# Kernel tuning notes

Measured on AMD Instinct MI355X. Metric: run time of the kernel, lower is better.

The kernel has to match this reference:

```python
"""Hybrid YOCO-style decoder trunk: stick-breaking self-attention layers, then sliding-window GQA layers with attention sinks that share one K/V.

Inputs:  x (BATCH, SEQ, D_MODEL) float32 plus learned parameters (see setup_inputs).
Output:  (BATCH, SEQ, D_MODEL) float32.

Layers 0..N_A-1 : x += StickBreakingAttn(RMSNorm(x)); x += SqReLU-MLP(RMSNorm(x))
shared K/V      : K, V = RMSNorm(x) @ W_kv + b_kv, from the stream after the last A layer (incl. its MLP)
Layers N_A..    : x += SWA-GQA-with-sinks(RMSNorm(x); shared K, V; T5 relative bias); x += SqReLU-MLP(RMSNorm(x))
final RMSNorm.
"""
import math
import jax, jax.numpy as jnp
from jax import lax

D_MODEL = 1024
BATCH = 8
SEQ = 4096
DEPTH = 4

N_A_LAYERS = DEPTH // 2
N_B_LAYERS = DEPTH - N_A_LAYERS

HEAD_DIM = 64
SB_HEADS = D_MODEL // HEAD_DIM
SWA_Q_HEADS = D_MODEL // HEAD_DIM
SWA_KV_HEADS = SWA_Q_HEADS // 8
SWA_GROUP = SWA_Q_HEADS // SWA_KV_HEADS
WINDOW = 128
BLOCK = 128
D_FF = 4 * D_MODEL
NUM_BUCKETS = 32
MAX_EXACT = NUM_BUCKETS // 2
MAX_DISTANCE = 128
EPS = 1e-5
NEG_INF = -1e30


def rmsnorm(x, g):
    xf = x.astype(jnp.float32)
    y = xf * lax.rsqrt(jnp.mean(xf * xf, axis=-1, keepdims=True) + EPS)
    return (y * g.astype(jnp.float32)).astype(x.dtype)


def sq_relu_mlp(x, w_up, w_down):
    u = jax.nn.relu(x @ w_up)
    return (u * u) @ w_down


def stick_breaking_attention(x, w_qkv, w_o):
    """A[t,s] = beta_ts * prod_{s<j<t}(1-beta_tj), beta = sigmoid(q.k/sqrt(d)), s < t only; o_t = sum_s A[t,s] v_s."""
    b, s_len, _ = x.shape
    nb = s_len // BLOCK
    scale = 1.0 / math.sqrt(HEAD_DIM)
    q, k, v = jnp.split(x @ w_qkv, 3, axis=-1)
    q = q.reshape(b, nb, BLOCK, SB_HEADS, HEAD_DIM).transpose(1, 0, 3, 2, 4)
    k = k.reshape(b, s_len, SB_HEADS, HEAD_DIM).transpose(0, 2, 1, 3)
    v = v.reshape(b, s_len, SB_HEADS, HEAD_DIM).transpose(0, 2, 1, 3)
    key_pos = jnp.arange(s_len)

    def one_block(args):
        q_blk, blk = args
        z = jnp.einsum('bhqd,bhkd->bhqk', q_blk, k, preferred_element_type=jnp.float32) * scale
        q_pos = blk * BLOCK + jnp.arange(BLOCK)
        causal = key_pos[None, :] < q_pos[:, None]
        log_1m = jnp.where(causal, jax.nn.log_sigmoid(-z), 0.0)
        after = lax.cumsum(log_1m, axis=3, reverse=True) - log_1m
        w = jnp.where(causal, jnp.exp(jax.nn.log_sigmoid(z) + after), 0.0)
        return jnp.einsum('bhqk,bhkd->bhqd', w.astype(v.dtype), v)

    o = lax.map(one_block, (q, jnp.arange(nb)))
    o = o.transpose(1, 0, 3, 2, 4).reshape(b, s_len, SB_HEADS * HEAD_DIM)
    return o @ w_o


def t5_bucket(n):
    """Causal T5 bucketing of distance n = t - s >= 0 into NUM_BUCKETS log-spaced buckets."""
    nf = jnp.maximum(n, 1).astype(jnp.float32)
    large = MAX_EXACT + (jnp.log(nf / MAX_EXACT) / math.log(MAX_DISTANCE / MAX_EXACT)
                         * (NUM_BUCKETS - MAX_EXACT)).astype(jnp.int32)
    large = jnp.minimum(large, NUM_BUCKETS - 1)
    return jnp.where(n < MAX_EXACT, n, large)


def band_distance():
    qi = jnp.arange(BLOCK)[:, None]
    kj = jnp.arange(2 * BLOCK)[None, :]
    return qi + BLOCK - kj


def relative_bias_band(rel_bias):
    bucket = t5_bucket(jnp.maximum(band_distance(), 0))
    bias = rel_bias.astype(jnp.float32)[bucket]
    return bias.transpose(2, 0, 1).reshape(SWA_KV_HEADS, SWA_GROUP, BLOCK, 2 * BLOCK)


def band_valid(nb):
    dist = band_distance()
    key_pos = jnp.arange(nb)[:, None, None] * BLOCK - BLOCK + jnp.arange(2 * BLOCK)[None, None, :]
    return (dist >= 0) & (dist < WINDOW) & (key_pos >= 0)


def to_band(t):
    """(B,S,G,dh) -> (B,nb,2*BLOCK,G,dh): keys of previous and current block for each query block."""
    b, s_len, g, dh = t.shape
    nb = s_len // BLOCK
    prev = jnp.pad(t, ((0, 0), (BLOCK, 0), (0, 0), (0, 0)))[:, :s_len].reshape(b, nb, BLOCK, g, dh)
    cur = t.reshape(b, nb, BLOCK, g, dh)
    return jnp.concatenate([prev, cur], axis=2)


def shared_kv(h, kv_norm, w_kv, b_kv):
    b, s_len, _ = h.shape
    kv = rmsnorm(h, kv_norm) @ w_kv + b_kv
    k, v = jnp.split(kv, 2, axis=-1)
    k = k.reshape(b, s_len, SWA_KV_HEADS, HEAD_DIM)
    v = v.reshape(b, s_len, SWA_KV_HEADS, HEAD_DIM)
    return to_band(k), to_band(v)


def swa_sink_attention(x, k_band, v_band, w_q, b_q, sinks, w_o, b_o, bias_band, valid):
    """Sliding-window GQA; softmax over window keys plus one learned sink logit per head."""
    b, s_len, _ = x.shape
    nb = s_len // BLOCK
    scale = 1.0 / math.sqrt(HEAD_DIM)
    q = (x @ w_q + b_q).reshape(b, nb, BLOCK, SWA_KV_HEADS, SWA_GROUP, HEAD_DIM)
    s = jnp.einsum('bnqgrd,bnkgd->bngrqk', q, k_band, preferred_element_type=jnp.float32) * scale
    s = s + bias_band[None, None]
    s = jnp.where(valid[None, :, None, None], s, NEG_INF)
    sink = jnp.broadcast_to(sinks.astype(jnp.float32).reshape(SWA_KV_HEADS, SWA_GROUP, 1, 1),
                            s.shape[:-1] + (1,))
    p = jax.nn.softmax(jnp.concatenate([s, sink], axis=-1), axis=-1)[..., :-1]
    o = jnp.einsum('bngrqk,bnkgd->bnqgrd', p.astype(v_band.dtype), v_band)
    return o.reshape(b, s_len, SWA_Q_HEADS * HEAD_DIM) @ w_o + b_o


def setup_inputs(seed: int = 0) -> dict:
    key = jax.random.key(seed)
    ks = jax.random.split(key, 20)
    f32 = jnp.float32

    def nrm(k, shape, fan_in):
        return jax.random.normal(k, shape, f32) * fan_in ** -0.5

    def gain(k, shape):
        return 1.0 + 0.02 * jax.random.normal(k, shape, f32)

    kv_width = 2 * SWA_KV_HEADS * HEAD_DIM
    return {
        "x": jax.random.normal(ks[0], (BATCH, SEQ, D_MODEL), f32),
        "a_norm": gain(ks[1], (N_A_LAYERS, D_MODEL)),
        "a_wqkv": nrm(ks[2], (N_A_LAYERS, D_MODEL, 3 * SB_HEADS * HEAD_DIM), D_MODEL),
        "a_wo": nrm(ks[3], (N_A_LAYERS, SB_HEADS * HEAD_DIM, D_MODEL), SB_HEADS * HEAD_DIM),
        "kv_norm": gain(ks[4], (D_MODEL,)),
        "w_kv": nrm(ks[5], (D_MODEL, kv_width), D_MODEL),
        "b_kv": 0.02 * jax.random.normal(ks[6], (kv_width,), f32),
        "b_norm": gain(ks[7], (N_B_LAYERS, D_MODEL)),
        "b_wq": nrm(ks[8], (N_B_LAYERS, D_MODEL, SWA_Q_HEADS * HEAD_DIM), D_MODEL),
        "b_bq": 0.02 * jax.random.normal(ks[9], (N_B_LAYERS, SWA_Q_HEADS * HEAD_DIM), f32),
        "b_sinks": 0.5 * jax.random.normal(ks[10], (N_B_LAYERS, SWA_Q_HEADS), f32),
        "b_wo": nrm(ks[11], (N_B_LAYERS, SWA_Q_HEADS * HEAD_DIM, D_MODEL), SWA_Q_HEADS * HEAD_DIM),
        "b_bo": 0.02 * jax.random.normal(ks[12], (N_B_LAYERS, D_MODEL), f32),
        "rel_bias": 0.5 * jax.random.normal(ks[13], (NUM_BUCKETS, SWA_Q_HEADS), f32),
        "mlp_norm": gain(ks[14], (DEPTH, D_MODEL)),
        "mlp_up": nrm(ks[15], (DEPTH, D_MODEL, D_FF), D_MODEL),
        "mlp_down": nrm(ks[16], (DEPTH, D_FF, D_MODEL), D_FF),
        "final_norm": gain(ks[17], (D_MODEL,)),
    }


def reference(x, a_norm, a_wqkv, a_wo, kv_norm, w_kv, b_kv, b_norm, b_wq, b_bq, b_sinks,
              b_wo, b_bo, rel_bias, mlp_norm, mlp_up, mlp_down, final_norm):
    nb = x.shape[1] // BLOCK
    bias_band = relative_bias_band(rel_bias)
    valid = band_valid(nb)
    h = x
    k_band = v_band = None
    for layer in range(DEPTH):
        if layer < N_A_LAYERS:
            h = h + stick_breaking_attention(rmsnorm(h, a_norm[layer]), a_wqkv[layer], a_wo[layer])
        else:
            j = layer - N_A_LAYERS
            if j == 0:
                k_band, v_band = shared_kv(h, kv_norm, w_kv, b_kv)
            h = h + swa_sink_attention(rmsnorm(h, b_norm[j]), k_band, v_band, b_wq[j], b_bq[j],
                                       b_sinks[j], b_wo[j], b_bo[j], bias_band, valid)
        h = h + sq_relu_mlp(rmsnorm(h, mlp_norm[layer]), mlp_up[layer], mlp_down[layer])
    return rmsnorm(h, final_norm)
```

## Files before the change

kernel.hip:

```cpp
#include <hip/hip_runtime.h>
#include <hip/hip_cooperative_groups.h>
#include <cstdio>
#include <cstdint>
namespace cg = cooperative_groups;
namespace pg8 {
#define PG8_LAS __attribute__((address_space(3)))
typedef unsigned short bf16_t;
typedef short bf16x8 __attribute__((ext_vector_type(8)));
typedef float f32x4 __attribute__((ext_vector_type(4)));
typedef unsigned u32x4 __attribute__((ext_vector_type(4)));
constexpr int BM = 256, BK = 64, HALF = 128, HTB = HALF * BK * 2  , STAGE_BYTES = 8 * HTB, NXCD = 8, WGM = 8;

__host__ __device__ __forceinline__ int lds_byte(int r, int c) { const int st = (r >> 4) * 2 + (c >> 5), rr = r & 15, cc = c & 31, ob = rr * 64 + cc * 2; return st * 1024 + (ob ^ (((ob >> 9) & 1) << 5)); }
__host__ __device__ __forceinline__ void stage_rc(int b, int& R, int& C) { const int st = b / 1024, sb = b % 1024, swz = sb ^ (((sb >> 9) & 1) << 5); R = (st >> 1) * 16 + swz / 64; C = (st & 1) * 32 + (swz % 64) / 2; }
__host__ __device__ __forceinline__ int perm32(int rho) { const int n = rho >> 4, i = rho & 15; return 8 * (i >> 2) + 4 * n + (i & 3); }

struct Unit { int pm, pn; };
struct Gemm { const bf16_t* A; const bf16_t* Bt; int M, N, K; };

struct StaticOrder {
    int nM, nN, nwg, G, c;
    __host__ __device__ void init(int M, int N, int G_, int c_) { nM = M / BM; nN = N / BM; nwg = nM * nN; G = G_; c = c_; }
    __host__ __device__ bool next(int i, Unit& u) const {
        const long L = (long)i * G + c; if (L >= nwg) return false;
        int wgid = (int)L; { const int q = nwg / NXCD, r = nwg % NXCD, xcd = wgid % NXCD, off = wgid / NXCD; wgid = (xcd < r ? xcd * (q + 1) : r * (q + 1) + (xcd - r) * q) + off; }
        const int nig = WGM * nN, gid = wgid / nig, fm = gid * WGM, gsz = (nM - fm) < WGM ? (nM - fm) : WGM;
        u.pm = fm + ((wgid % nig) % gsz); u.pn = (wgid % nig) / gsz; return true;
    }
    __device__ __forceinline__ void a_ready(const Unit&) const {}
    __device__ __forceinline__ void done(const Unit&) const {}
};

__device__ __forceinline__ unsigned cvt_pk_bf16(float lo, float hi) { unsigned r; asm volatile("v_cvt_pk_bf16_f32 %0, %1, %2" : "=v"(r) : "v"(lo), "v"(hi)); return r; }
typedef float f32x2 __attribute__((ext_vector_type(2)));
typedef unsigned u32x2 __attribute__((ext_vector_type(2)));
constexpr float RMS_EPS = 1e-5f;
constexpr int DM = 1024, SEQ = 4096, FF = 4096;
__device__ __forceinline__ float rstd_of(float ssq) { return 1.0f / sqrtf(ssq * (1.0f / 1024.0f) + RMS_EPS); }
__device__ __forceinline__ unsigned short bf1(float v) { return (unsigned short)(cvt_pk_bf16(v, 0.f) & 0xffffu); }

struct EpiQKV {
    static constexpr bool PERM = true, AFTER_DRAIN = false;
    bf16_t* Q; bf16_t* K; bf16_t* VT; const float* ssq;
    __device__ __forceinline__ void operator()(const f32x4 (&acc)[2][2][4][2], const Unit& u, int wr, int wc, int fr, int fq) const {
        const int row0 = u.pm * BM + wr * 64 + fr;
        const int t = u.pn >> 2, col0 = (u.pn & 3) * BM + wc * 32 + 8 * fq;
        if (t < 2) {
#pragma unroll
            for (int ai = 0; ai < 2; ++ai)
#pragma unroll
                for (int m = 0; m < 4; ++m) { const int row = row0 + ai * HALF + m * 16; const float rs = rstd_of(ssq[row]);
                    bf16_t* rowp = t == 0 ? Q + (size_t)row * DM + col0 : K + ((size_t)((row >> 12) * 16 + (col0 >> 6)) * SEQ + (row & 4095)) * 64 + (col0 & 63);
                    const size_t bjstep = t == 0 ? (size_t)HALF : (size_t)2 * SEQ * 64;
#pragma unroll
                    for (int bj = 0; bj < 2; ++bj) { const f32x4 v0 = acc[ai][bj][m][0] * rs, v1 = acc[ai][bj][m][1] * rs; u32x4 w;
                        w.x = cvt_pk_bf16(v0[0], v0[1]); w.y = cvt_pk_bf16(v0[2], v0[3]); w.z = cvt_pk_bf16(v1[0], v1[1]); w.w = cvt_pk_bf16(v1[2], v1[3]);
                        *(u32x4*)(rowp + bj * bjstep) = w; } }
        } else {
#pragma unroll
            for (int ai = 0; ai < 2; ++ai)
#pragma unroll
                for (int m = 0; m < 4; ++m) { asm volatile("" ::: "memory"); const int row = row0 + ai * HALF + m * 16; const float rs = rstd_of(ssq[row]); const int b = row >> 12, s = row & 4095;
                    bf16_t* cp = VT + ((((size_t)(b * 16 + (col0 >> 6))) * 128 + (s >> 5)) * 64 + (col0 & 63)) * 32 + (s & 31);
#pragma unroll
                    for (int bj = 0; bj < 2; ++bj)
#pragma unroll
                        for (int n = 0; n < 2; ++n)
#pragma unroll
                            for (int j = 0; j < 4; ++j) cp[(size_t)bj * (2 * 128 * 64 * 32) + (4 * n + j) * 32] = bf1(acc[ai][bj][m][n][j] * rs); }
        }
    }
};

template <bool HAS_KV> struct EpiQB {
    static constexpr bool PERM = true, AFTER_DRAIN = false;
    bf16_t* Q; bf16_t* Ksh; bf16_t* VTsh; const float* bq; const float* bkv; const float* ssq;
    __device__ __forceinline__ void operator()(const f32x4 (&acc)[2][2][4][2], const Unit& u, int wr, int wc, int fr, int fq) const {
        const int row0 = u.pm * BM + wr * 64 + fr;
        if (!HAS_KV || u.pn < 4) {
            const int col0 = u.pn * BM + wc * 32 + 8 * fq;
#pragma unroll
            for (int ai = 0; ai < 2; ++ai)
#pragma unroll
                for (int m = 0; m < 4; ++m) { const int row = row0 + ai * HALF + m * 16; const float rs = rstd_of(ssq[row]); bf16_t* rowp = Q + (size_t)row * DM + col0;
#pragma unroll
                    for (int bj = 0; bj < 2; ++bj) { const f32x4 b0 = *(const f32x4*)(bq + col0 + bj * HALF), b1 = *(const f32x4*)(bq + col0 + bj * HALF + 4);
                        const f32x4 v0 = acc[ai][bj][m][0] * rs + b0, v1 = acc[ai][bj][m][1] * rs + b1; u32x4 w;
                        w.x = cvt_pk_bf16(v0[0], v0[1]); w.y = cvt_pk_bf16(v0[2], v0[3]); w.z = cvt_pk_bf16(v1[0], v1[1]); w.w = cvt_pk_bf16(v1[2], v1[3]);
                        *(u32x4*)(rowp + bj * HALF) = w; }
                    asm volatile("" ::: "memory"); }
        } else {
            const int c0 = wc * 32 + 8 * fq;
#pragma unroll
            for (int ai = 0; ai < 2; ++ai)
#pragma unroll
                for (int m = 0; m < 4; ++m) { const int row = row0 + ai * HALF + m * 16; const float rs = rstd_of(ssq[row]); const int b = row >> 12, s = row & 4095;
                    { const f32x4 b0 = *(const f32x4*)(bkv + c0), b1 = *(const f32x4*)(bkv + c0 + 4);
                      const f32x4 v0 = acc[ai][0][m][0] * rs + b0, v1 = acc[ai][0][m][1] * rs + b1; u32x4 w;
                      w.x = cvt_pk_bf16(v0[0], v0[1]); w.y = cvt_pk_bf16(v0[2], v0[3]); w.z = cvt_pk_bf16(v1[0], v1[1]); w.w = cvt_pk_bf16(v1[2], v1[3]);
                      *(u32x4*)(Ksh + ((size_t)(b * 2 + (c0 >> 6)) * SEQ + s) * 64 + (c0 & 63)) = w; }
                    bf16_t* cp = VTsh + ((((size_t)(b * 2 + (c0 >> 6))) * 128 + (s >> 5)) * 64 + (c0 & 63)) * 32 + (s & 31);
#pragma unroll
                    for (int n = 0; n < 2; ++n) { const f32x4 bb = *(const f32x4*)(bkv + 128 + c0 + 4 * n);
#pragma unroll
                        for (int j = 0; j < 4; ++j) cp[(4 * n + j) * 32] = bf1(acc[ai][1][m][n][j] * rs + bb[j]); }
                    asm volatile("" ::: "memory"); }
        }
    }
};

struct EpiUp {
    static constexpr bool PERM = true, AFTER_DRAIN = false;
    bf16_t* U; const float* ssq;
    __device__ __forceinline__ void operator()(const f32x4 (&acc)[2][2][4][2], const Unit& u, int wr, int wc, int fr, int fq) const {
        const int row0 = u.pm * BM + wr * 64 + fr, col0 = u.pn * BM + wc * 32 + 8 * fq;
#pragma unroll
        for (int ai = 0; ai < 2; ++ai)
#pragma unroll
            for (int m = 0; m < 4; ++m) { const int row = row0 + ai * HALF + m * 16; const float rs = rstd_of(ssq[row]); bf16_t* rowp = U + (size_t)row * FF + col0;
#pragma unroll
                for (int bj = 0; bj < 2; ++bj) { f32x4 v0 = acc[ai][bj][m][0] * rs, v1 = acc[ai][bj][m][1] * rs;
#pragma unroll
                    for (int j = 0; j < 4; ++j) { const float a = fmaxf(v0[j], 0.f), b = fmaxf(v1[j], 0.f); v0[j] = a * a; v1[j] = b * b; }
                    u32x4 w; w.x = cvt_pk_bf16(v0[0], v0[1]); w.y = cvt_pk_bf16(v0[2], v0[3]); w.z = cvt_pk_bf16(v1[0], v1[1]); w.w = cvt_pk_bf16(v1[2], v1[3]);
                    *(u32x4*)(rowp + bj * HALF) = w; } }
    }
};

struct EpiResid {
    static constexpr bool PERM = false, AFTER_DRAIN = false;
    const float* base; float* out; bf16_t* hb; const float* bias; float* ssq_out;
    __device__ __forceinline__ void operator()(const f32x4 (&acc)[2][2][4][2], const Unit& u, int wr, int wc, int fr, int fq) const {
        const int row0 = u.pm * BM + wr * 64 + fr, col0 = u.pn * BM + wc * 32 + 4 * fq;
        f32x4 bv[2][2];
#pragma unroll
        for (int bj = 0; bj < 2; ++bj)
#pragma unroll
            for (int n = 0; n < 2; ++n) bv[bj][n] = bias ? *(const f32x4*)(bias + col0 + bj * HALF + n * 16) : (f32x4){0.f, 0.f, 0.f, 0.f};
#pragma unroll
        for (int ai = 0; ai < 2; ++ai)
#pragma unroll
            for (int m = 0; m < 4; ++m) { const int row = row0 + ai * HALF + m * 16; const size_t off = (size_t)row * DM + col0; float s = 0.f;
#pragma unroll
                for (int bj = 0; bj < 2; ++bj)
#pragma unroll
                    for (int n = 0; n < 2; ++n) { const f32x4 bs = *(const f32x4*)(base + off + bj * HALF + n * 16); const f32x4 v = bs + acc[ai][bj][m][n] + bv[bj][n];
                        *(f32x4*)(out + off + bj * HALF + n * 16) = v; u32x2 w; w.x = cvt_pk_bf16(v[0], v[1]); w.y = cvt_pk_bf16(v[2], v[3]);
                        *(u32x2*)(hb + off + bj * HALF + n * 16) = w; s += (v[0] * v[0] + v[1] * v[1]) + (v[2] * v[2] + v[3] * v[3]); }
                s += __shfl_xor(s, 16); s += __shfl_xor(s, 32);
                if (fq == 0) atomicAdd(ssq_out + row, s);
                asm volatile("" ::: "memory"); }
    }
};

template <class Epi, class Sched, bool ALIGN_EPI = false, bool SP2 = false>
__device__ __forceinline__ void gemm_phase(PG8_LAS unsigned char* lds, const Gemm g, const Sched& S, const Epi& E) {
    int tid_l = threadIdx.x; asm volatile("" : "+v"(tid_l));
    const int tid = tid_l, wid = __builtin_amdgcn_readfirstlane(tid >> 6), lane = tid & 63, wr = wid >> 2, wc = wid & 3, fr = lane & 15, fq = lane >> 4;
    const int K = g.K, nt = K / BK;
    unsigned voffA[2], voffB[2];
#pragma unroll
    for (int i = 0; i < 2; ++i) { int R, C; stage_rc(tid * 16 + i * 8192, R, C); const int Rb = Epi::PERM ? ((R & ~31) + perm32(R & 31)) : R;
        voffA[i] = (unsigned)(R * K + C) * 2u; voffB[i] = (unsigned)(Rb * K + C) * 2u; }
    const size_t kstep = (size_t)(BK * 2);
    const size_t hstep = (size_t)HALF * K * 2;
    const size_t tstep = 2 * hstep;
    const unsigned ldsw = (unsigned)wid * 1024u;
    const int aoff = lds_byte(wr * 64 + fr, fq * 8), boff = lds_byte(wc * 32 + fr, fq * 8);
#define PG8_SA(b, h) (((b) * 2 + (h)) * HTB)
#define PG8_SB(b, h) ((4 + (b) * 2 + (h)) * HTB)
#define PG8_STAGE(bufoff, gbase, voff) do { _Pragma("unroll") for (int _i = 0; _i < 2; ++_i) \
        __builtin_amdgcn_global_load_lds((const unsigned*)((const char*)(gbase) + (voff)[_i]), (PG8_LAS unsigned*)(lds + (bufoff) + ldsw + _i * 8192), 16, 0, 0); } while (0)
#define PG8_LDA(dst, b, h) do { _Pragma("unroll") for (int m = 0; m < 4; ++m) _Pragma("unroll") for (int k = 0; k < 2; ++k) dst[m][k] = *(const PG8_LAS bf16x8*)(lds + PG8_SA(b, h) + aoff + m * 2048 + k * 1024); } while (0)
#define PG8_LDB(dst, b, h) do { _Pragma("unroll") for (int n = 0; n < 2; ++n) _Pragma("unroll") for (int k = 0; k < 2; ++k) dst[n][k] = *(const PG8_LAS bf16x8*)(lds + PG8_SB(b, h) + boff + n * 2048 + k * 1024); } while (0)
#define PG8_MMA(ai, bj, At, Bt) do { __builtin_amdgcn_s_setprio(1); _Pragma("unroll") for (int m = 0; m < 4; ++m) _Pragma("unroll") for (int n = 0; n < 2; ++n) _Pragma("unroll") for (int k = 0; k < 2; ++k) \
        acc[ai][bj][m][n] = __builtin_amdgcn_mfma_f32_16x16x32_bf16(Bt[n][k], At[m][k], acc[ai][bj][m][n], 0, 0, 0); __builtin_amdgcn_s_setprio(0); } while (0)
#define PG8_WAIT_V(n) asm volatile("s_waitcnt vmcnt(" #n ")" ::: "memory")
#define PG8_WAIT_L(n) asm volatile("s_waitcnt lgkmcnt(" #n ")" ::: "memory")
#define PG8_BAR __builtin_amdgcn_s_barrier()
#define PG8_SCHED __builtin_amdgcn_sched_barrier(0)
    Unit cur, nxt; int ui = 0;
    if (!S.next(0, cur)) return;
    f32x4 acc[2][2][4][2];
#pragma unroll
    for (int a = 0; a < 2; ++a)
#pragma unroll
        for (int b = 0; b < 2; ++b)
#pragma unroll
            for (int m = 0; m < 4; ++m)
#pragma unroll
                for (int n = 0; n < 2; ++n) acc[a][b][m][n] = (f32x4){0.f, 0.f, 0.f, 0.f};
    bf16x8 At[4][2], B0[2][2], B1[2][2];
    const char* cA = (const char*)g.A + (size_t)cur.pm * tstep; const char* cB = (const char*)g.Bt + (size_t)cur.pn * tstep;
    S.a_ready(cur);
    if constexpr (SP2) {
        PG8_STAGE(PG8_SB(0, 0), cB, voffB); PG8_STAGE(PG8_SB(0, 1), cB + hstep, voffB); PG8_STAGE(PG8_SA(0, 0), cA, voffA); PG8_STAGE(PG8_SA(0, 1), cA + hstep, voffA);
        if (wr == 1) PG8_BAR;
        PG8_WAIT_V(2); PG8_BAR;
        PG8_STAGE(PG8_SB(1, 0), cB + kstep, voffB); PG8_STAGE(PG8_SA(1, 0), cA + kstep, voffA); PG8_STAGE(PG8_SB(1, 1), cB + hstep + kstep, voffB);
        PG8_WAIT_V(6); PG8_BAR;
    } else {
        PG8_STAGE(PG8_SB(0, 0), cB, voffB); PG8_STAGE(PG8_SA(0, 0), cA, voffA); PG8_STAGE(PG8_SB(0, 1), cB + hstep, voffB); PG8_STAGE(PG8_SA(0, 1), cA + hstep, voffA);
        if (wr == 1) PG8_BAR;
// ... 31 lines not shown
            PG8_LDB(B0, 1, 0); PG8_SCHED; PG8_LDA(At, 1, 0); PG8_STAGE(PG8_SA(0, 1), a2 + hstep, voffA);
            PG8_WAIT_L(8); PG8_BAR; PG8_WAIT_L(0); PG8_MMA(0, 0, At, B0); PG8_BAR; PG8_SCHED;
            PG8_LDB(B1, 1, 1); PG8_STAGE(PG8_SB(1, 0), b3, voffB);
            PG8_BAR; PG8_WAIT_L(0); PG8_MMA(0, 1, At, B1); PG8_BAR;
            PG8_LDA(At, 1, 1); PG8_STAGE(PG8_SA(1, 0), a3, voffA);
            PG8_BAR; PG8_WAIT_L(0); PG8_MMA(1, 0, At, B0); PG8_BAR; PG8_SCHED;
            PG8_STAGE(PG8_SB(1, 1), b3 + hstep, voffB);
            PG8_WAIT_V(6); PG8_BAR; PG8_MMA(1, 1, At, B1); PG8_BAR;
            }
        }
        if constexpr (ALIGN_EPI) { if (wr == 0) PG8_BAR; }
        if constexpr (!Epi::AFTER_DRAIN) { E(acc, cur, wr, wc, fr, fq); S.done(cur); }
        if (!has_next) break;
#pragma unroll
        for (int a = 0; a < 2; ++a)
#pragma unroll
            for (int b = 0; b < 2; ++b)
#pragma unroll
                for (int m = 0; m < 4; ++m)
#pragma unroll
                    for (int n = 0; n < 2; ++n) acc[a][b][m][n] = (f32x4){0.f, 0.f, 0.f, 0.f};
        cur = nxt; cA = nA; cB = nB; ++ui;
        if constexpr (ALIGN_EPI) { if (wr == 1) PG8_BAR; }
    }
    PG8_WAIT_V(0);
    if constexpr (!ALIGN_EPI) { if (wr == 0) PG8_BAR; }
    PG8_BAR;
    if constexpr (Epi::AFTER_DRAIN) { E.fused(acc, cur, wr, wc, fr, fq, lds, wid, lane); S.done(cur); }
#undef PG8_SA
#undef PG8_SB
#undef PG8_STAGE
#undef PG8_LDA
#undef PG8_LDB
#undef PG8_MMA
#undef PG8_WAIT_V
#undef PG8_WAIT_L
#undef PG8_BAR
#undef PG8_SCHED
}
}

#define LAS __attribute__((address_space(3)))
typedef unsigned short bf16;
typedef unsigned v4u __attribute__((ext_vector_type(4)));
typedef unsigned v2u __attribute__((ext_vector_type(2)));
typedef float f32x4 __attribute__((ext_vector_type(4)));
typedef float f32x16 __attribute__((ext_vector_type(16)));
typedef short bf16x8 __attribute__((ext_vector_type(8)));
using pg8::cvt_pk_bf16;

constexpr int NWAVES = 8;
constexpr int BATCH = 8, SEQ = 4096, D = 1024, FF = 4096, M = BATCH * SEQ;
constexpr size_t MiB = 1u << 20;
constexpr size_t WS_SSQ = 0;
constexpr size_t WS_BAR = 1280 * 1024;
constexpr size_t WS_TAB = 1536 * 1024;
constexpr size_t WS_WA_QKV = 2 * MiB, WS_WA_O = 8 * MiB, WA_STRIDE = 8 * MiB;
constexpr size_t WS_WB_Q0 = 18 * MiB;
constexpr size_t WS_WB_Q1 = 21 * MiB;
constexpr size_t WS_WB_O = 23 * MiB;
constexpr size_t WS_WUP = 27 * MiB, WS_WDN = 35 * MiB, WM_STRIDE = 16 * MiB;
constexpr size_t WS_HB = 92 * MiB;
constexpr size_t WS_KSH = 156 * MiB, WS_VTSH = 164 * MiB;
constexpr size_t WS_BIG = 172 * MiB;
constexpr size_t WS_END = 428 * MiB;
constexpr int LDS_BYTES = 147456;

__device__ __forceinline__ float wave_sum(float v) {
#pragma unroll
    for (int o = 1; o < 64; o <<= 1) v += __shfl_xor(v, o);
    return v;
}
typedef float f32x2_t __attribute__((ext_vector_type(2))); typedef __bf16 bf16x2_t __attribute__((ext_vector_type(2)));
__device__ __forceinline__ unsigned pk2(float lo, float hi) { f32x2_t v = {lo, hi}; bf16x2_t b = __builtin_convertvector(v, bf16x2_t); return __builtin_bit_cast(unsigned, b); }

__device__ __forceinline__ void transpose_item(const float* W, const float* gain, int K, int N, bf16* WT, int row_off, LAS float* scr, int item, int lane) {
    const int nblk = N / 32, kb = item / nblk, nb = item % nblk, k0 = 64 * kb, n0 = 32 * nb;
    const float* wp = W + (size_t)(k0 + (lane >> 5)) * N + n0 + (lane & 31);
    float v[32];
#pragma unroll
    for (int i = 0; i < 32; ++i) v[i] = wp[(size_t)(2 * i) * N];
    const int c = lane & 7;
    f32x4 g0 = {1.f, 1.f, 1.f, 1.f}, g1 = {1.f, 1.f, 1.f, 1.f};
    if (gain) { g0 = *(const f32x4*)(gain + k0 + 8 * c); g1 = *(const f32x4*)(gain + k0 + 8 * c + 4); }
#pragma unroll
    for (int i = 0; i < 32; ++i) scr[(2 * i + (lane >> 5)) * 33 + (lane & 31)] = v[i];
    asm volatile("s_waitcnt lgkmcnt(0)" ::: "memory");
#pragma unroll
    for (int j = 0; j < 4; ++j) { const int n = (lane >> 3) + 8 * j; const LAS float* s = scr + (8 * c) * 33 + n;
        v4u o; o.x = pk2(s[0 * 33] * g0.x, s[1 * 33] * g0.y); o.y = pk2(s[2 * 33] * g0.z, s[3 * 33] * g0.w); o.z = pk2(s[4 * 33] * g1.x, s[5 * 33] * g1.y); o.w = pk2(s[6 * 33] * g1.z, s[7 * 33] * g1.w);
        *(v4u*)(WT + (size_t)(row_off + n0 + n) * K + k0 + 8 * c) = o; }
    asm volatile("s_waitcnt lgkmcnt(0)" ::: "memory");
}

__device__ __forceinline__ int pi32(int m) { return (m & ~12) | ((m & 4) << 1) | ((m & 8) >> 1); }
#define MFMA32(a, b, c) __builtin_amdgcn_mfma_f32_32x32x16_bf16((a), (b), (c), 0, 0, 0)
constexpr float LOG2E = 1.4426950408889634f, LN2 = 0.6931471805599453f;

__device__ __forceinline__ void sb_attn_phase(const bf16* Q, const bf16* K, const bf16* VT, bf16* O, int gw, int ngw, int lane_in) {
    int lane = lane_in; asm volatile("" : "+v"(lane));
    const int ql = lane & 31, hi = lane >> 5, kperm = pi32(ql);
    for (int unit = gw; unit < BATCH * 16 * (SEQ / 32); unit += ngw) {
        const int qt = unit & 127, bh = unit >> 7, h = bh & 15, b = bh >> 4, q0 = qt * 32, t = q0 + ql;
        const size_t tok0 = (size_t)b * SEQ;
        const bf16* qp = Q + (tok0 + q0 + ql) * D + h * 64 + 8 * hi;
        bf16x8 qf[4];
#pragma unroll
        for (int kk = 0; kk < 4; ++kk) qf[kk] = *(const bf16x8*)(qp + 16 * kk);
        f32x16 o0, o1;
#pragma unroll
        for (int r = 0; r < 16; ++r) { o0[r] = 0.f; o1[r] = 0.f; }
        float carry = 0.f;
        const bf16* kbase = K + ((size_t)(b * 16 + h) * SEQ + kperm) * 64 + 8 * hi;
        const bf16* vbase = VT + (((size_t)(b * 16 + h) * 128) * 64 + ql) * 32 + 8 * hi;
        bf16x8 kf[4], vf[2][2], kn[4], vn[2][2];
        { const int k0 = q0;
#pragma unroll
          for (int kk = 0; kk < 4; ++kk) kf[kk] = *(const bf16x8*)(kbase + (size_t)k0 * 64 + 16 * kk);
// ... 280 lines not shown
#define REP_SB 1
#endif
#ifndef REP_SWA
#define REP_SWA 1
#endif
#ifndef REP_UP
#define REP_UP 1
#endif
#ifndef EXTRA_SYNC
#define EXTRA_SYNC 0
#endif
#ifndef ONLY
#define ONLY -1
#endif
#define PH(n) (ONLY < 0 || ONLY == (n))
struct Args { const float* in[18]; float* out; unsigned char* ws; };

__global__ void __launch_bounds__(NWAVES * 64, 2) yoco_fwd(Args args) {
    extern __shared__ __attribute__((aligned(16))) unsigned char lds_raw[];
    cg::grid_group grid = cg::this_grid();
    LAS unsigned char* lds = (LAS unsigned char*)lds_raw;
    const int tid = threadIdx.x, lane = tid & 63, wave = __builtin_amdgcn_readfirstlane(tid >> 6);
    const int G = gridDim.x, bx = blockIdx.x;
    const int vcu = (G % 8 == 0) ? (bx % 8) * (G / 8) + bx / 8 : bx;
    const int gw = vcu * NWAVES + wave, NGW = G * NWAVES;
    volatile LAS unsigned long long* slots = (volatile LAS unsigned long long*)(lds + 131072 + 2048);
    if (tid == 0) {
#pragma unroll
        for (int i = 0; i < 18; ++i) slots[i] = (unsigned long long)args.in[i];
        slots[18] = (unsigned long long)args.out; slots[19] = (unsigned long long)args.ws;
    }
    __syncthreads();
#define GP(i) ((const float*)(((unsigned long long)(unsigned)__builtin_amdgcn_readfirstlane((unsigned)(slots[i] >> 32)) << 32) | (unsigned long long)(unsigned)__builtin_amdgcn_readfirstlane((unsigned)slots[i])))
#define P_x GP(0)
#define P_a_norm GP(1)
#define P_a_wqkv GP(2)
#define P_a_wo GP(3)
#define P_kv_norm GP(4)
#define P_w_kv GP(5)
#define P_b_kv GP(6)
#define P_b_norm GP(7)
#define P_b_wq GP(8)
#define P_b_bq GP(9)
#define P_b_sinks GP(10)
#define P_b_wo GP(11)
#define P_b_bo GP(12)
#define P_rel_bias GP(13)
#define P_mlp_norm GP(14)
#define P_mlp_up GP(15)
#define P_mlp_down GP(16)
#define P_final_norm GP(17)
#define P_out ((float*)GP(18))
#define P_ws ((unsigned char*)GP(19))
#define P_ssq ((float*)(P_ws + WS_SSQ))
#define P_tabg ((float*)(P_ws + WS_TAB))
#define P_HB ((bf16*)(P_ws + WS_HB))
#define P_KSH ((bf16*)(P_ws + WS_KSH))
#define P_VTSH ((bf16*)(P_ws + WS_VTSH))
#define P_U ((bf16*)(P_ws + WS_BIG))
#define P_Qb ((bf16*)(P_ws + WS_BIG))
#define P_Kb ((bf16*)(P_ws + WS_BIG + 64 * MiB))
#define P_VTb ((bf16*)(P_ws + WS_BIG + 128 * MiB))
#define P_Ob ((bf16*)(P_ws + WS_BIG + 192 * MiB))

    for (int rep = 0; rep < REP_PRO; ++rep) if (PH(0)) {
        LAS float* scr = (LAS float*)(lds + wave * 16384);
        constexpr int I_QKV = (D / 64) * (3 * D / 32), I_DD = (D / 64) * (D / 32), I_KV = (D / 64) * (256 / 32), I_UP = (D / 64) * (FF / 32), I_DN = (FF / 64) * (D / 32);
        constexpr int NITEMS = 2 * (I_QKV + I_DD) + (I_DD + I_KV) + I_DD + 2 * I_DD + 4 * (I_UP + I_DN);
        for (int it = gw; it < NITEMS; it += NGW) {
            int r = it; bool done = false;
#pragma unroll
            for (int l = 0; l < 2; ++l) {
                if (!done && r < I_QKV) { transpose_item(P_a_wqkv + (size_t)l * D * 3 * D, P_a_norm + l * D, D, 3 * D, (bf16*)(P_ws + WS_WA_QKV + l * WA_STRIDE), 0, scr, r, lane); done = true; } if (!done) r -= I_QKV;
                if (!done && r < I_DD) { transpose_item(P_a_wo + (size_t)l * D * D, nullptr, D, D, (bf16*)(P_ws + WS_WA_O + l * WA_STRIDE), 0, scr, r, lane); done = true; } if (!done) r -= I_DD;
            }
            if (!done && r < I_DD) { transpose_item(P_b_wq, P_b_norm, D, D, (bf16*)(P_ws + WS_WB_Q0), 0, scr, r, lane); done = true; } if (!done) r -= I_DD;
            if (!done && r < I_KV) { transpose_item(P_w_kv, P_kv_norm, D, 256, (bf16*)(P_ws + WS_WB_Q0), 1024, scr, r, lane); done = true; } if (!done) r -= I_KV;
            if (!done && r < I_DD) { transpose_item(P_b_wq + (size_t)D * D, P_b_norm + D, D, D, (bf16*)(P_ws + WS_WB_Q1), 0, scr, r, lane); done = true; } if (!done) r -= I_DD;
#pragma unroll
            for (int j = 0; j < 2; ++j) { if (!done && r < I_DD) { transpose_item(P_b_wo + (size_t)j * D * D, nullptr, D, D, (bf16*)(P_ws + WS_WB_O + j * 2 * MiB), 0, scr, r, lane); done = true; } if (!done) r -= I_DD; }
#pragma unroll
            for (int l = 0; l < 4; ++l) {
                if (!done && r < I_UP) { transpose_item(P_mlp_up + (size_t)l * D * FF, P_mlp_norm + l * D, D, FF, (bf16*)(P_ws + WS_WUP + l * WM_STRIDE), 0, scr, r, lane); done = true; } if (!done) r -= I_UP;
                if (!done && r < I_DN) { transpose_item(P_mlp_down + (size_t)l * FF * D, nullptr, FF, D, (bf16*)(P_ws + WS_WDN + l * WM_STRIDE), 0, scr, r, lane); done = true; } if (!done) r -= I_DN;
            }
        }
        { const float* xp = P_x; bf16* hbp = P_HB; float* sq = P_ssq;
          for (int m = gw; m < M; m += 2 * NGW) {
            const int m2 = m + NGW;
            const f32x4* xr = (const f32x4*)(xp + (size_t)m * D) + lane; const f32x4* xr2 = (const f32x4*)(xp + (size_t)m2 * D) + lane;
            f32x4 va[4], vb[4];
#pragma unroll
            for (int j = 0; j < 4; ++j) { va[j] = xr[64 * j]; vb[j] = xr2[64 * j]; }
            unsigned long long* o8 = (unsigned long long*)(hbp + (size_t)m * D) + lane; unsigned long long* o82 = (unsigned long long*)(hbp + (size_t)m2 * D) + lane;
            float s = 0.f, s2 = 0.f;
#pragma unroll
            for (int j = 0; j < 4; ++j) { const f32x4 v = va[j], w = vb[j];
                s += (v.x * v.x + v.y * v.y) + (v.z * v.z + v.w * v.w); s2 += (w.x * w.x + w.y * w.y) + (w.z * w.z + w.w * w.w);
                o8[64 * j] = (unsigned long long)pk2(v.x, v.y) | ((unsigned long long)pk2(v.z, v.w) << 32);
                o82[64 * j] = (unsigned long long)pk2(w.x, w.y) | ((unsigned long long)pk2(w.z, w.w) << 32); }
            s = wave_sum(s); s2 = wave_sum(s2);
            if (lane == 0) { sq[m] = s; sq[m2] = s2; }
          } }
        { float* sq = P_ssq; for (int i = bx * (NWAVES * 64) + tid; i < 8 * M; i += G * NWAVES * 64) sq[M + i] = 0.f; }
        if (bx == 0) for (int i = tid; i < XCD_BAR_WORDS; i += NWAVES * 64) ((unsigned*)(P_ws + WS_BAR))[i] = 0u;
        for (int i = bx * (NWAVES * 64) + tid; i < 16 * 128; i += G * NWAVES * 64) {
            const int h = i >> 7, n = i & 127;
            int bucket = n;
            if (n >= 16) { const int lg = 16 + (int)(logf((float)n / 16.0f) / 2.0794415416798357f * 16.0f); bucket = lg < 31 ? lg : 31; }
            P_tabg[i] = P_rel_bias[bucket * 16 + h];
        }
    }
    grid.sync();
    volatile LAS unsigned* bst = (volatile LAS unsigned*)(lds + 131072 + 1024);
    if (tid < 2) bst[tid] = 0u;
    __syncthreads();
    XcdBarrier xbar = xcd_barrier_post((unsigned*)(P_ws + WS_BAR), bst);
#define GRID_BAR() xcd_barrier(xbar)

    for (int layer = 0; layer < 4; ++layer) {
        const float* ssq_in = P_ssq + (size_t)(2 * layer) * M;
        float* ssq_mid = P_ssq + (size_t)(2 * layer + 1) * M;
        float* ssq_out = P_ssq + (size_t)(2 * layer + 2) * M;
        const float* resid_in = layer == 0 ? P_x : P_out;
        if (layer < 2) {
            for (int rep = 0; rep < REP_QKV; ++rep) if (PH(1)) { pg8::Gemm g{P_HB, (const bf16*)(P_ws + WS_WA_QKV + layer * WA_STRIDE), M, 3 * D, D}; pg8::StaticOrder S; S.init(M, 3 * D, G, bx);
              pg8::EpiQKV E{P_Qb, P_Kb, P_VTb, ssq_in};
              pg8::gemm_phase<pg8::EpiQKV, pg8::StaticOrder, true, true>(lds, g, S, E); }
            GRID_BAR();
#ifdef NAIVE_SB
            if (PH(2)) sb_attn_naive(P_Qb, P_Kb, P_VTb, P_Ob, bx * 512 + tid, G * 512);
#else
            for (int rep = 0; rep < REP_SB; ++rep) if (PH(2)) sb_attn_phase(P_Qb, P_Kb, P_VTb, P_Ob, gw, NGW, lane);
#endif
            GRID_BAR();
            if (PH(3)) { pg8::Gemm g{P_Ob, (const bf16*)(P_ws + WS_WA_O + layer * WA_STRIDE), M, D, D}; pg8::StaticOrder S; S.init(M, D, G, bx);
              pg8::EpiResid E{resid_in, P_out, P_HB, nullptr, ssq_mid};
              pg8::gemm_phase<pg8::EpiResid, pg8::StaticOrder, true, true>(lds, g, S, E); }
            GRID_BAR();
        } else {
            const int j = layer - 2;
            if (PH(4)) { if (j == 0) { pg8::Gemm g{P_HB, (const bf16*)(P_ws + WS_WB_Q0), M, 1280, D}; pg8::StaticOrder S; S.init(M, 1280, G, bx);
              pg8::EpiQB<true> E{P_Qb, P_KSH, P_VTSH, P_b_bq, P_b_kv, ssq_in};
              pg8::gemm_phase<pg8::EpiQB<true>, pg8::StaticOrder, true, true>(lds, g, S, E); }
            else { pg8::Gemm g{P_HB, (const bf16*)(P_ws + WS_WB_Q1), M, D, D}; pg8::StaticOrder S; S.init(M, D, G, bx);
              pg8::EpiQB<false> E{P_Qb, P_KSH, P_VTSH, P_b_bq + D, P_b_kv, ssq_in};
              pg8::gemm_phase<pg8::EpiQB<false>, pg8::StaticOrder, true, true>(lds, g, S, E); } }
            { int t2 = tid; asm volatile("" : "+v"(t2)); LAS float* tab = (LAS float*)lds; const float* tg = P_tabg; for (int i = t2; i < 16 * 128; i += NWAVES * 64) tab[i] = tg[i]; }
            GRID_BAR();
#ifdef NAIVE_SWA
            if (PH(5)) swa_attn_naive(P_Qb, P_KSH, P_VTSH, P_Ob, P_b_sinks + j * 16, P_tabg, bx * 512 + tid, G * 512);
#else
            for (int rep = 0; rep < REP_SWA; ++rep) if (PH(5)) swa_attn_phase(P_Qb, P_KSH, P_VTSH, P_Ob, P_b_sinks + j * 16, (const LAS float*)lds, gw, NGW, lane);
#endif
            GRID_BAR();
            if (PH(3)) { pg8::Gemm g{P_Ob, (const bf16*)(P_ws + WS_WB_O + j * 2 * MiB), M, D, D}; pg8::StaticOrder S; S.init(M, D, G, bx);
              pg8::EpiResid E{resid_in, P_out, P_HB, P_b_bo + j * D, ssq_mid};
              pg8::gemm_phase<pg8::EpiResid, pg8::StaticOrder, true, true>(lds, g, S, E); }
            GRID_BAR();
        }
        for (int rep = 0; rep < REP_UP; ++rep) if (PH(6)) { pg8::Gemm g{P_HB, (const bf16*)(P_ws + WS_WUP + layer * WM_STRIDE), M, FF, D}; pg8::StaticOrder S; S.init(M, FF, G, bx);
          pg8::EpiUp E{P_U, ssq_mid};
          pg8::gemm_phase<pg8::EpiUp, pg8::StaticOrder, true, true>(lds, g, S, E); }
        for (int rep = 0; rep < EXTRA_SYNC; ++rep) GRID_BAR();
        GRID_BAR();
        if (PH(7)) { pg8::Gemm g{P_U, (const bf16*)(P_ws + WS_WDN + layer * WM_STRIDE), M, D, FF}; pg8::StaticOrder S; S.init(M, D, G, bx);
          pg8::EpiResid E{P_out, P_out, P_HB, nullptr, ssq_out};
          pg8::gemm_phase<pg8::EpiResid, pg8::StaticOrder, true, true>(lds, g, S, E); }
        GRID_BAR();
    }
    if (PH(8)) {
        int lane_f = tid & 63; asm volatile("" : "+v"(lane_f));
        const float* ssq_fin = P_ssq + (size_t)8 * M;
        f32x4 gv[4];
#pragma unroll
        for (int j = 0; j < 4; ++j) gv[j] = ((const f32x4*)P_final_norm)[lane_f + 64 * j];
        float* op = P_out;
        for (int m = gw; m < M; m += 2 * NGW) {
            const int m2 = m + NGW;
            f32x4* xr = (f32x4*)(op + (size_t)m * D) + lane_f; f32x4* xr2 = (f32x4*)(op + (size_t)m2 * D) + lane_f;
            const float rs = pg8::rstd_of(ssq_fin[m]), rs2 = pg8::rstd_of(ssq_fin[m2]);
            f32x4 va[4], vb[4];
#pragma unroll
            for (int j = 0; j < 4; ++j) { va[j] = xr[64 * j]; vb[j] = xr2[64 * j]; }
#pragma unroll
            for (int j = 0; j < 4; ++j) { xr[64 * j] = va[j] * rs * gv[j]; xr2[64 * j] = vb[j] * rs2 * gv[j]; }
        }
    }
}

extern "C" void kernel_launch(void* const* d_in, const int* in_sizes, int n_in, void* d_out, int out_size, void* d_ws, size_t ws_size, hipStream_t stream) {
    static int grid = 0;
    if (grid == 0) {
        if (n_in != 18 || out_size != M * D || ws_size < WS_END) { fprintf(stderr, "kernel_launch: unexpected shapes (n_in %d, out %d, ws %zu)\n", n_in, out_size, ws_size); grid = -1; return; }
        int dev = 0, cus = 0, per_cu = 0;
        hipGetDevice(&dev);
        hipDeviceGetAttribute(&cus, hipDeviceAttributeMultiprocessorCount, dev);
        if (hipFuncSetAttribute((const void*)yoco_fwd, hipFuncAttributeMaxDynamicSharedMemorySize, LDS_BYTES) != hipSuccess) { fprintf(stderr, "kernel_launch: hipFuncSetAttribute failed\n"); grid = -1; return; }
        if (hipOccupancyMaxActiveBlocksPerMultiprocessor(&per_cu, (const void*)yoco_fwd, NWAVES * 64, LDS_BYTES) != hipSuccess || per_cu < 1) { fprintf(stderr, "kernel_launch: occupancy query failed (%d)\n", per_cu); per_cu = 1; }
        (void)hipGetLastError();
        grid = cus * per_cu;
        fprintf(stderr, "kernel_launch: grid %d (cus %d x %d)\n", grid, cus, per_cu);
    }
    if (grid < 0) return;
    Args a{};
    for (int i = 0; i < 18; ++i) a.in[i] = (const float*)d_in[i];
    a.out = (float*)d_out; a.ws = (unsigned char*)d_ws;
    void* kargs[] = {&a};
    hipError_t e = hipLaunchCooperativeKernel((const void*)yoco_fwd, dim3(grid), dim3(NWAVES * 64), kargs, LDS_BYTES, stream);
    if (e != hipSuccess) fprintf(stderr, "kernel_launch: cooperative launch failed: %s (grid %d)\n", hipGetErrorString(e), grid);
}
```

Measured before the change: 4.086 ms.

## Keep residual stream in bf16 only and use fixed-point integer sum-of-squares atomics

The residual epilogues now read the previous residual from the bf16 hidden buffer and no longer write an fp32 residual copy to the output; only layer 0 reads the fp32 input. The final norm converts the bf16 stream back to fp32. Per-row sum-of-squares accumulators become 64-bit fixed-point integers, which makes the atomic adds deterministic. This removes a large amount of fp32 residual read and write traffic per GEMM epilogue. The cost is that the residual stream accumulates bf16 rounding across layers, and the fixed-point sum-of-squares can lose precision or overflow.

```diff
diff --git a/kernel.hip b/kernel.hip
--- a/kernel.hip
+++ b/kernel.hip
@@ -36,12 +36,14 @@
 typedef unsigned u32x2 __attribute__((ext_vector_type(2)));
 constexpr float RMS_EPS = 1e-5f;
 constexpr int DM = 1024, SEQ = 4096, FF = 4096;
-__device__ __forceinline__ float rstd_of(float ssq) { return 1.0f / sqrtf(ssq * (1.0f / 1024.0f) + RMS_EPS); }
+typedef unsigned long long u64;
+constexpr float SSQ_FIX = 1048576.0f;
+__device__ __forceinline__ float rstd_of(u64 q) { return 1.0f / sqrtf((float)q * (1.0f / (SSQ_FIX * 1024.0f)) + RMS_EPS); }
 __device__ __forceinline__ unsigned short bf1(float v) { return (unsigned short)(cvt_pk_bf16(v, 0.f) & 0xffffu); }
 
 struct EpiQKV {
     static constexpr bool PERM = true, AFTER_DRAIN = false;
-    bf16_t* Q; bf16_t* K; bf16_t* VT; const float* ssq;
+    bf16_t* Q; bf16_t* K; bf16_t* VT; const u64* ssq;
     __device__ __forceinline__ void operator()(const f32x4 (&acc)[2][2][4][2], const Unit& u, int wr, int wc, int fr, int fq) const {
         const int row0 = u.pm * BM + wr * 64 + fr;
         const int t = u.pn >> 2, col0 = (u.pn & 3) * BM + wc * 32 + 8 * fq;
@@ -74,7 +76,7 @@
 
 template <bool HAS_KV> struct EpiQB {
     static constexpr bool PERM = true, AFTER_DRAIN = false;
-    bf16_t* Q; bf16_t* Ksh; bf16_t* VTsh; const float* bq; const float* bkv; const float* ssq;
+    bf16_t* Q; bf16_t* Ksh; bf16_t* VTsh; const float* bq; const float* bkv; const u64* ssq;
     __device__ __forceinline__ void operator()(const f32x4 (&acc)[2][2][4][2], const Unit& u, int wr, int wc, int fr, int fq) const {
         const int row0 = u.pm * BM + wr * 64 + fr;
         if (!HAS_KV || u.pn < 4) {
@@ -111,7 +113,7 @@
 
 struct EpiUp {
     static constexpr bool PERM = true, AFTER_DRAIN = false;
-    bf16_t* U; const float* ssq;
+    bf16_t* U; const u64* ssq;
     __device__ __forceinline__ void operator()(const f32x4 (&acc)[2][2][4][2], const Unit& u, int wr, int wc, int fr, int fq) const {
         const int row0 = u.pm * BM + wr * 64 + fr, col0 = u.pn * BM + wc * 32 + 8 * fq;
 #pragma unroll
@@ -127,9 +129,9 @@
     }
 };
 
-struct EpiResid {
+template <bool BASE_F32> struct EpiResid {
     static constexpr bool PERM = false, AFTER_DRAIN = false;
-    const float* base; float* out; bf16_t* hb; const float* bias; float* ssq_out;
+    const float* basef; bf16_t* hb; const float* bias; u64* ssq_out;
     __device__ __forceinline__ void operator()(const f32x4 (&acc)[2][2][4][2], const Unit& u, int wr, int wc, int fr, int fq) const {
         const int row0 = u.pm * BM + wr * 64 + fr, col0 = u.pn * BM + wc * 32 + 4 * fq;
         f32x4 bv[2][2];
@@ -144,11 +146,15 @@
 #pragma unroll
                 for (int bj = 0; bj < 2; ++bj)
 #pragma unroll
-                    for (int n = 0; n < 2; ++n) { const f32x4 bs = *(const f32x4*)(base + off + bj * HALF + n * 16); const f32x4 v = bs + acc[ai][bj][m][n] + bv[bj][n];
-                        *(f32x4*)(out + off + bj * HALF + n * 16) = v; u32x2 w; w.x = cvt_pk_bf16(v[0], v[1]); w.y = cvt_pk_bf16(v[2], v[3]);
+                    for (int n = 0; n < 2; ++n) { f32x4 bs;
+                        if (BASE_F32) bs = *(const f32x4*)(basef + off + bj * HALF + n * 16);
+                        else { const u32x2 b2 = *(const u32x2*)(hb + off + bj * HALF + n * 16);
+                               bs[0] = __uint_as_float(b2.x << 16); bs[1] = __uint_as_float(b2.x & 0xffff0000u); bs[2] = __uint_as_float(b2.y << 16); bs[3] = __uint_as_float(b2.y & 0xffff0000u); }
+                        const f32x4 v = bs + acc[ai][bj][m][n] + bv[bj][n];
+                        u32x2 w; w.x = cvt_pk_bf16(v[0], v[1]); w.y = cvt_pk_bf16(v[2], v[3]);
                         *(u32x2*)(hb + off + bj * HALF + n * 16) = w; s += (v[0] * v[0] + v[1] * v[1]) + (v[2] * v[2] + v[3] * v[3]); }
                 s += __shfl_xor(s, 16); s += __shfl_xor(s, 32);
-                if (fq == 0) atomicAdd(ssq_out + row, s);
+                if (fq == 0) atomicAdd(ssq_out + row, (u64)(s * SSQ_FIX));
                 asm volatile("" ::: "memory"); }
     }
 };
@@ -286,7 +292,7 @@
 constexpr int NWAVES = 8;
 constexpr int BATCH = 8, SEQ = 4096, D = 1024, FF = 4096, M = BATCH * SEQ;
 constexpr size_t MiB = 1u << 20;
-constexpr size_t WS_SSQ = 0;
+constexpr size_t WS_SSQ = 428 * MiB;
 constexpr size_t WS_BAR = 1280 * 1024;
 constexpr size_t WS_TAB = 1536 * 1024;
 constexpr size_t WS_WA_QKV = 2 * MiB, WS_WA_O = 8 * MiB, WA_STRIDE = 8 * MiB;
@@ -297,7 +303,7 @@
 constexpr size_t WS_HB = 92 * MiB;
 constexpr size_t WS_KSH = 156 * MiB, WS_VTSH = 164 * MiB;
 constexpr size_t WS_BIG = 172 * MiB;
-constexpr size_t WS_END = 428 * MiB;
+constexpr size_t WS_END = 431 * MiB;
 constexpr int LDS_BYTES = 147456;
 
 __device__ __forceinline__ float wave_sum(float v) {
@@ -684,7 +690,7 @@
 #define P_final_norm GP(17)
 #define P_out ((float*)GP(18))
 #define P_ws ((unsigned char*)GP(19))
-#define P_ssq ((float*)(P_ws + WS_SSQ))
+#define P_ssq ((pg8::u64*)(P_ws + WS_SSQ))
 #define P_tabg ((float*)(P_ws + WS_TAB))
 #define P_HB ((bf16*)(P_ws + WS_HB))
 #define P_KSH ((bf16*)(P_ws + WS_KSH))
@@ -717,7 +723,7 @@
                 if (!done && r < I_DN) { transpose_item(P_mlp_down + (size_t)l * FF * D, nullptr, FF, D, (bf16*)(P_ws + WS_WDN + l * WM_STRIDE), 0, scr, r, lane); done = true; } if (!done) r -= I_DN;
             }
         }
-        { const float* xp = P_x; bf16* hbp = P_HB; float* sq = P_ssq;
+        { const float* xp = P_x; bf16* hbp = P_HB; pg8::u64* sq = P_ssq;
           for (int m = gw; m < M; m += 2 * NGW) {
             const int m2 = m + NGW;
             const f32x4* xr = (const f32x4*)(xp + (size_t)m * D) + lane; const f32x4* xr2 = (const f32x4*)(xp + (size_t)m2 * D) + lane;
@@ -732,9 +738,9 @@
                 o8[64 * j] = (unsigned long long)pk2(v.x, v.y) | ((unsigned long long)pk2(v.z, v.w) << 32);
                 o82[64 * j] = (unsigned long long)pk2(w.x, w.y) | ((unsigned long long)pk2(w.z, w.w) << 32); }
             s = wave_sum(s); s2 = wave_sum(s2);
-            if (lane == 0) { sq[m] = s; sq[m2] = s2; }
+            if (lane == 0) { sq[m] = (pg8::u64)(s * pg8::SSQ_FIX); sq[m2] = (pg8::u64)(s2 * pg8::SSQ_FIX); }
           } }
-        { float* sq = P_ssq; for (int i = bx * (NWAVES * 64) + tid; i < 8 * M; i += G * NWAVES * 64) sq[M + i] = 0.f; }
+        { pg8::u64* sq = P_ssq; for (int i = bx * (NWAVES * 64) + tid; i < 8 * M; i += G * NWAVES * 64) sq[M + i] = 0ull; }
         if (bx == 0) for (int i = tid; i < XCD_BAR_WORDS; i += NWAVES * 64) ((unsigned*)(P_ws + WS_BAR))[i] = 0u;
         for (int i = bx * (NWAVES * 64) + tid; i < 16 * 128; i += G * NWAVES * 64) {
             const int h = i >> 7, n = i & 127;
@@ -751,10 +757,9 @@
 #define GRID_BAR() xcd_barrier(xbar)
 
     for (int layer = 0; layer < 4; ++layer) {
-        const float* ssq_in = P_ssq + (size_t)(2 * layer) * M;
-        float* ssq_mid = P_ssq + (size_t)(2 * layer + 1) * M;
-        float* ssq_out = P_ssq + (size_t)(2 * layer + 2) * M;
-        const float* resid_in = layer == 0 ? P_x : P_out;
+        const pg8::u64* ssq_in = P_ssq + (size_t)(2 * layer) * M;
+        pg8::u64* ssq_mid = P_ssq + (size_t)(2 * layer + 1) * M;
+        pg8::u64* ssq_out = P_ssq + (size_t)(2 * layer + 2) * M;
         if (layer < 2) {
             for (int rep = 0; rep < REP_QKV; ++rep) if (PH(1)) { pg8::Gemm g{P_HB, (const bf16*)(P_ws + WS_WA_QKV + layer * WA_STRIDE), M, 3 * D, D}; pg8::StaticOrder S; S.init(M, 3 * D, G, bx);
               pg8::EpiQKV E{P_Qb, P_Kb, P_VTb, ssq_in};
@@ -767,8 +772,8 @@
 #endif
             GRID_BAR();
             if (PH(3)) { pg8::Gemm g{P_Ob, (const bf16*)(P_ws + WS_WA_O + layer * WA_STRIDE), M, D, D}; pg8::StaticOrder S; S.init(M, D, G, bx);
-              pg8::EpiResid E{resid_in, P_out, P_HB, nullptr, ssq_mid};
-              pg8::gemm_phase<pg8::EpiResid, pg8::StaticOrder, true, true>(lds, g, S, E); }
+              if (layer == 0) { pg8::EpiResid<true> E{P_x, P_HB, nullptr, ssq_mid}; pg8::gemm_phase<pg8::EpiResid<true>, pg8::StaticOrder, true, true>(lds, g, S, E); }
+              else { pg8::EpiResid<false> E{nullptr, P_HB, nullptr, ssq_mid}; pg8::gemm_phase<pg8::EpiResid<false>, pg8::StaticOrder, true, true>(lds, g, S, E); } }
             GRID_BAR();
         } else {
             const int j = layer - 2;
@@ -787,8 +792,8 @@
 #endif
             GRID_BAR();
             if (PH(3)) { pg8::Gemm g{P_Ob, (const bf16*)(P_ws + WS_WB_O + j * 2 * MiB), M, D, D}; pg8::StaticOrder S; S.init(M, D, G, bx);
-              pg8::EpiResid E{resid_in, P_out, P_HB, P_b_bo + j * D, ssq_mid};
-              pg8::gemm_phase<pg8::EpiResid, pg8::StaticOrder, true, true>(lds, g, S, E); }
+              pg8::EpiResid<false> E{nullptr, P_HB, P_b_bo + j * D, ssq_mid};
+              pg8::gemm_phase<pg8::EpiResid<false>, pg8::StaticOrder, true, true>(lds, g, S, E); }
             GRID_BAR();
         }
         for (int rep = 0; rep < REP_UP; ++rep) if (PH(6)) { pg8::Gemm g{P_HB, (const bf16*)(P_ws + WS_WUP + layer * WM_STRIDE), M, FF, D}; pg8::StaticOrder S; S.init(M, FF, G, bx);
@@ -797,26 +802,31 @@
         for (int rep = 0; rep < EXTRA_SYNC; ++rep) GRID_BAR();
         GRID_BAR();
         if (PH(7)) { pg8::Gemm g{P_U, (const bf16*)(P_ws + WS_WDN + layer * WM_STRIDE), M, D, FF}; pg8::StaticOrder S; S.init(M, D, G, bx);
-          pg8::EpiResid E{P_out, P_out, P_HB, nullptr, ssq_out};
-          pg8::gemm_phase<pg8::EpiResid, pg8::StaticOrder, true, true>(lds, g, S, E); }
+          pg8::EpiResid<false> E{nullptr, P_HB, nullptr, ssq_out};
+          pg8::gemm_phase<pg8::EpiResid<false>, pg8::StaticOrder, true, true>(lds, g, S, E); }
         GRID_BAR();
     }
     if (PH(8)) {
         int lane_f = tid & 63; asm volatile("" : "+v"(lane_f));
-        const float* ssq_fin = P_ssq + (size_t)8 * M;
+        const pg8::u64* ssq_fin = P_ssq + (size_t)8 * M;
         f32x4 gv[4];
 #pragma unroll
         for (int j = 0; j < 4; ++j) gv[j] = ((const f32x4*)P_final_norm)[lane_f + 64 * j];
-        float* op = P_out;
+        float* op = P_out; const bf16* hp = P_HB;
         for (int m = gw; m < M; m += 2 * NGW) {
             const int m2 = m + NGW;
+            const v2u* hr = (const v2u*)(hp + (size_t)m * D) + lane_f; const v2u* hr2 = (const v2u*)(hp + (size_t)m2 * D) + lane_f;
             f32x4* xr = (f32x4*)(op + (size_t)m * D) + lane_f; f32x4* xr2 = (f32x4*)(op + (size_t)m2 * D) + lane_f;
             const float rs = pg8::rstd_of(ssq_fin[m]), rs2 = pg8::rstd_of(ssq_fin[m2]);
-            f32x4 va[4], vb[4];
-#pragma unroll
-            for (int j = 0; j < 4; ++j) { va[j] = xr[64 * j]; vb[j] = xr2[64 * j]; }
-#pragma unroll
-            for (int j = 0; j < 4; ++j) { xr[64 * j] = va[j] * rs * gv[j]; xr2[64 * j] = vb[j] * rs2 * gv[j]; }
+            v2u ha[4], hb2[4];
+#pragma unroll
+            for (int j = 0; j < 4; ++j) { ha[j] = hr[64 * j]; hb2[j] = hr2[64 * j]; }
+#pragma unroll
+            for (int j = 0; j < 4; ++j) {
+                f32x4 a, c;
+                a[0] = __uint_as_float(ha[j].x << 16); a[1] = __uint_as_float(ha[j].x & 0xffff0000u); a[2] = __uint_as_float(ha[j].y << 16); a[3] = __uint_as_float(ha[j].y & 0xffff0000u);
+                c[0] = __uint_as_float(hb2[j].x << 16); c[1] = __uint_as_float(hb2[j].x & 0xffff0000u); c[2] = __uint_as_float(hb2[j].y << 16); c[3] = __uint_as_float(hb2[j].y & 0xffff0000u);
+                xr[64 * j] = a * rs * gv[j]; xr2[64 * j] = c * rs2 * gv[j]; }
         }
     }
 }
```

Result: faster. 3.809 ms (-6.8%).
